# Performance work log

Hardware: AMD Instinct MI355X
Metric: run time of the kernel (lower is better)

Reference implementation:

```python
import math
import jax
import jax.numpy as jnp
from jax import lax
import numpy as np

D_MODEL = 1024
BATCH = 1
SEQ = 16384
DEPTH = 2
DEC_BATCH = 16
DEC_SEQ = 16
PAST_LEN = 4096

CHUNK = 64
D_MIX = 1024
HEAD_DIM = 64
A_HEADS = 8
A_PREV_CHUNKS = 8
REL_CLIP = 128
B_WIDTH = 256
CONV_WIDTH = 3
C_HEADS = 4
C_QK_DIM = 32
C_V_DIM = 64
C_WIDTH = 256
ROPE_DIMS = 8
ROPE_THETA = 500000.0
Q_BLOCK = 128
NORM_EPS = 1e-6
SUBLN_EPS = 1e-5
SPLITS = (512, 512, 512, 512, 256, 256, 256, 256, 256, 256, 256, 256)
D_IN_PROJ = 4096


def rmsnorm(x, g, eps=NORM_EPS):
    xf = x.astype(jnp.float32)
    y = xf * lax.rsqrt(jnp.mean(xf * xf, axis=-1, keepdims=True) + eps)
    return (y * g.astype(jnp.float32)).astype(x.dtype)


def split_projection(h, w_in):
    z = jnp.einsum('bsd,de->bse', h, w_in)
    bounds = np.cumsum(np.array(SPLITS))[:-1].tolist()
    return jnp.split(z, bounds, axis=-1)


def partial_rope(x, pos):
    half = ROPE_DIMS // 2
    inv_freq = ROPE_THETA ** (-jnp.arange(half, dtype=jnp.float32) * (2.0 / ROPE_DIMS))
    ang = pos.astype(jnp.float32)[:, None] * inv_freq[None, :]
    cos = jnp.cos(ang)[:, None, None, :]
    sin = jnp.sin(ang)[:, None, None, :]
    xr = x[..., :ROPE_DIMS].astype(jnp.float32)
    x1, x2 = xr[..., :half], xr[..., half:]
    rot = jnp.concatenate([x1 * cos - x2 * sin, x2 * cos + x1 * sin], axis=-1).astype(x.dtype)
    return jnp.concatenate([rot, x[..., ROPE_DIMS:]], axis=-1)


def rel_bias_lookup(table, dist):
    idx = jnp.clip(dist, -REL_CLIP, REL_CLIP) + REL_CLIP
    return table.astype(jnp.float32)[:, idx]


def band_attention_prompt(q, k, v, rel_bias):
    B, S, H, Dh = q.shape
    nc = S // CHUNK
    band = (A_PREV_CHUNKS + 1) * CHUNK
    pad = ((0, 0), (A_PREV_CHUNKS * CHUNK, 0), (0, 0), (0, 0))
    kp = jnp.pad(k, pad).reshape(B, nc + A_PREV_CHUNKS, CHUNK, H, Dh)
    vp = jnp.pad(v, pad).reshape(B, nc + A_PREV_CHUNKS, CHUNK, H, Dh)
    kb = jnp.concatenate([kp[:, j:j + nc] for j in range(A_PREV_CHUNKS + 1)], axis=2)
    vb = jnp.concatenate([vp[:, j:j + nc] for j in range(A_PREV_CHUNKS + 1)], axis=2)
    qc = q.reshape(B, nc, CHUNK, H, Dh)
    s = jnp.einsum('bcqhd,bckhd->bchqk', qc, kb).astype(jnp.float32) * (Dh ** -0.5)
    r = jnp.arange(band)
    dist = jnp.arange(CHUNK)[:, None] + A_PREV_CHUNKS * CHUNK - r[None, :]
    s = s + rel_bias_lookup(rel_bias, dist)[None, None]
    key_pos = jnp.arange(nc)[:, None] * CHUNK - A_PREV_CHUNKS * CHUNK + r[None, :]
    s = jnp.where((key_pos >= 0)[None, :, None, None, :], s, -jnp.inf)
    p = jax.nn.softmax(s, axis=-1).astype(v.dtype)
    o = jnp.einsum('bchqk,bckhd->bcqhd', p, vb)
    return o.reshape(B, S, H * Dh)


def band_attention_sample(q, k, v, cache_k, cache_v, rel_bias):
    B, T, H, Dh = q.shape
    W = cache_k.shape[1]
    kk = jnp.concatenate([cache_k, k], axis=1)
    vv = jnp.concatenate([cache_v, v], axis=1)
    s = jnp.einsum('bqhd,bkhd->bhqk', q, kk).astype(jnp.float32) * (Dh ** -0.5)
    dist = jnp.arange(T)[:, None] + W - jnp.arange(W + T)[None, :]
    s = s + rel_bias_lookup(rel_bias, dist)[None]
    p = jax.nn.softmax(s, axis=-1).astype(v.dtype)
    o = jnp.einsum('bhqk,bkhd->bqhd', p, vv)
    return o.reshape(B, T, H * Dh)


def causal_conv(up, w, T):
    out = up[:, 0:T] * w[0]
    for j in range(1, CONV_WIDTH):
        out = out + up[:, j:j + T] * w[j]
    return out


def diff_lambda(lq1, lk1, lq2, lk2, lam_init):
    f = lambda a: a.astype(jnp.float32)
    return jnp.exp(jnp.sum(f(lq1) * f(lk1))) - jnp.exp(jnp.sum(f(lq2) * f(lk2))) + lam_init


def diff_combine(s, lam, v):
    p = jax.nn.softmax(s, axis=-1)
    a = p[:, :, 0] - lam * p[:, :, 1]
    return jnp.einsum('bhqk,bkhe->bqhe', a.astype(v.dtype), v)


def diff_attention_prompt(q, k, v, lam):
    B, S, H, _, d = q.shape
    nb = S // Q_BLOCK
    q_blocks = jnp.moveaxis(q.reshape(B, nb, Q_BLOCK, H, 2, d), 1, 0)
    key_chunk = jnp.arange(S) // CHUNK

    def one_block(args):
        qb, bi = args
        q_chunk = (bi * Q_BLOCK + jnp.arange(Q_BLOCK)) // CHUNK
        s = jnp.einsum('bqhmd,bkhmd->bhmqk', qb, k).astype(jnp.float32) * (d ** -0.5)
        s = jnp.where((key_chunk[None, :] <= q_chunk[:, None])[None, None, None], s, -jnp.inf)
        return diff_combine(s, lam, v)

    o = lax.map(one_block, (q_blocks, jnp.arange(nb)))
    return jnp.moveaxis(o, 0, 1).reshape(B, S, H, -1)


def diff_attention_sample(q, k, v, cache_k, cache_v, lam):
    d = q.shape[-1]
    kk = jnp.concatenate([cache_k, k], axis=1)
    vv = jnp.concatenate([cache_v, v], axis=1)
    s = jnp.einsum('bqhmd,bkhmd->bhmqk', q, kk).astype(jnp.float32) * (d ** -0.5)
    return diff_combine(s, lam, vv)


def merge_branches(o_a, a_g, o_b, b_g, o_c, c_g, w_out):
    y = jnp.concatenate([o_a * jax.nn.silu(a_g), o_b * jax.nn.silu(b_g), o_c * jax.nn.silu(c_g)], axis=-1)
    return jnp.einsum('bse,ed->bsd', y, w_out)


def prompt_layer(x, g, w_in, w_out, rel_bias, conv_w, subln_g, lam, lam_init):
    B, S, _ = x.shape
    h = rmsnorm(x, g)
    a_q, a_k, a_v, a_g, b_b, b_c, b_h, b_g, c_q, c_k, c_v, c_g = split_projection(h, w_in)
    k = a_k.reshape(B, S, A_HEADS, HEAD_DIM)
    v = a_v.reshape(B, S, A_HEADS, HEAD_DIM)
    o_a = band_attention_prompt(a_q.reshape(B, S, A_HEADS, HEAD_DIM), k, v, rel_bias)
    keep = min(A_PREV_CHUNKS * CHUNK, S)
    up = jnp.pad(b_c * b_h, ((0, 0), (CONV_WIDTH - 1, 0), (0, 0)))
    o_b = b_b * causal_conv(up, conv_w, S)
    pos = jnp.arange(S)
    cq = partial_rope(c_q.reshape(B, S, C_HEADS, 2, C_QK_DIM), pos)
    ck = partial_rope(c_k.reshape(B, S, C_HEADS, 2, C_QK_DIM), pos)
    cv = c_v.reshape(B, S, C_HEADS, C_V_DIM)
    o = diff_attention_prompt(cq, ck, cv, lam)
    o_c = (rmsnorm(o, subln_g, SUBLN_EPS) * (1.0 - lam_init)).reshape(B, S, C_WIDTH)
    y = x + merge_branches(o_a, a_g, o_b, b_g, o_c, c_g, w_out)
    return y, (k[:, S - keep:], v[:, S - keep:], up[:, -(CONV_WIDTH - 1):], ck, cv)


def sample_layer(x, ca_k, ca_v, c_conv, cc_k, cc_v, g, w_in, w_out, rel_bias, conv_w, subln_g, lam, lam_init):
    B, T, _ = x.shape
    past = cc_k.shape[1]
    h = rmsnorm(x, g)
    a_q, a_k, a_v, a_g, b_b, b_c, b_h, b_g, c_q, c_k, c_v, c_g = split_projection(h, w_in)
    k = a_k.reshape(B, T, A_HEADS, HEAD_DIM)
    v = a_v.reshape(B, T, A_HEADS, HEAD_DIM)
    o_a = band_attention_sample(a_q.reshape(B, T, A_HEADS, HEAD_DIM), k, v, ca_k, ca_v, rel_bias)
    up = jnp.concatenate([c_conv, b_c * b_h], axis=1)
    o_b = b_b * causal_conv(up, conv_w, T)
    pos = past + jnp.arange(T)
    cq = partial_rope(c_q.reshape(B, T, C_HEADS, 2, C_QK_DIM), pos)
    ck = partial_rope(c_k.reshape(B, T, C_HEADS, 2, C_QK_DIM), pos)
    cv = c_v.reshape(B, T, C_HEADS, C_V_DIM)
    o = diff_attention_sample(cq, ck, cv, cc_k, cc_v, lam)
    o_c = (rmsnorm(o, subln_g, SUBLN_EPS) * (1.0 - lam_init)).reshape(B, T, C_WIDTH)
    y = x + merge_branches(o_a, a_g, o_b, b_g, o_c, c_g, w_out)
    return y, (k, v, up[:, -(CONV_WIDTH - 1):], ck, cv)


def setup_inputs(seed: int = 0) -> dict:
    key = jax.random.key(seed)
    ks = jax.random.split(key, 20)
    a_win = min(A_PREV_CHUNKS * CHUNK, PAST_LEN)

    def nrm(k, shape, scale=1.0):
        return scale * jax.random.normal(k, shape, dtype=jnp.float32)

    return {
        'x_prompt': nrm(ks[0], (BATCH, SEQ, D_MODEL)),
        'x_sample': nrm(ks[1], (DEC_BATCH, DEC_SEQ, D_MODEL)),
        'cache_a_k': nrm(ks[2], (DEPTH, DEC_BATCH, a_win, A_HEADS, HEAD_DIM)),
        'cache_a_v': nrm(ks[3], (DEPTH, DEC_BATCH, a_win, A_HEADS, HEAD_DIM)),
        'state_conv': nrm(ks[4], (DEPTH, DEC_BATCH, CONV_WIDTH - 1, B_WIDTH)),
        'cache_c_k': nrm(ks[5], (DEPTH, DEC_BATCH, PAST_LEN, C_HEADS, 2, C_QK_DIM)),
        'cache_c_v': nrm(ks[6], (DEPTH, DEC_BATCH, PAST_LEN, C_HEADS, C_V_DIM)),
        'norm_g': 1.0 + nrm(ks[7], (DEPTH, D_MODEL), 0.05),
        'w_in': nrm(ks[8], (DEPTH, D_MODEL, D_IN_PROJ), D_MODEL ** -0.5),
        'w_out': nrm(ks[9], (DEPTH, D_MIX, D_MODEL), D_MIX ** -0.5),
        'rel_bias': nrm(ks[10], (DEPTH, A_HEADS, 2 * REL_CLIP + 1), 0.2),
        'conv_w': nrm(ks[11], (DEPTH, CONV_WIDTH, B_WIDTH), CONV_WIDTH ** -0.5),
        'lam_q1': nrm(ks[12], (DEPTH, C_QK_DIM), 0.1),
        'lam_k1': nrm(ks[13], (DEPTH, C_QK_DIM), 0.1),
        'lam_q2': nrm(ks[14], (DEPTH, C_QK_DIM), 0.1),
        'lam_k2': nrm(ks[15], (DEPTH, C_QK_DIM), 0.1),
        'subln_g': 1.0 + nrm(ks[16], (DEPTH, C_V_DIM), 0.05),
        'final_g': 1.0 + nrm(ks[17], (D_MODEL,), 0.05),
    }


def reference(x_prompt, x_sample, cache_a_k, cache_a_v, state_conv, cache_c_k, cache_c_v,
              norm_g, w_in, w_out, rel_bias, conv_w, lam_q1, lam_k1, lam_q2, lam_k2, subln_g, final_g):
    xp, xs = x_prompt, x_sample
    p_ak, p_av, p_conv, p_ck, p_cv = [], [], [], [], []
    s_ak, s_av, s_conv, s_ck, s_cv = [], [], [], [], []
    for l in range(DEPTH):
        lam_init = 0.8 - 0.6 * math.exp(-0.3 * l)
        lam = diff_lambda(lam_q1[l], lam_k1[l], lam_q2[l], lam_k2[l], lam_init)
        xp, (ak, av, cs, ck, cv) = prompt_layer(xp, norm_g[l], w_in[l], w_out[l], rel_bias[l],
                                                conv_w[l], subln_g[l], lam, lam_init)
        p_ak.append(ak); p_av.append(av); p_conv.append(cs); p_ck.append(ck); p_cv.append(cv)
        xs, (ak, av, cs, ck, cv) = sample_layer(xs, cache_a_k[l], cache_a_v[l], state_conv[l],
                                                cache_c_k[l], cache_c_v[l], norm_g[l], w_in[l], w_out[l],
                                                rel_bias[l], conv_w[l], subln_g[l], lam, lam_init)
        s_ak.append(ak); s_av.append(av); s_conv.append(cs); s_ck.append(ck); s_cv.append(cv)
    y_prompt = rmsnorm(xp, final_g)
    y_sample = rmsnorm(xs, final_g)
    return (y_prompt, y_sample,
            jnp.stack(p_ak), jnp.stack(p_av), jnp.stack(p_conv), jnp.stack(p_ck), jnp.stack(p_cv),
            jnp.stack(s_ak), jnp.stack(s_av), jnp.stack(s_conv), jnp.stack(s_ck), jnp.stack(s_cv))
```

## Files before the change

### kernel.hip

```cpp
#include <hip/hip_runtime.h>
#include <hip/hip_cooperative_groups.h>
#include <cstdio>
#include <cstdint>
namespace cg = cooperative_groups;
namespace pg8 {
#define PG8_LAS __attribute__((address_space(3)))
typedef unsigned short bf16_t;
typedef short bf16x8 __attribute__((ext_vector_type(8)));
typedef float f32x4 __attribute__((ext_vector_type(4)));
typedef unsigned u32x4 __attribute__((ext_vector_type(4)));
constexpr int BM = 256, BK = 64, HALF = 128, HTB = HALF * BK * 2  , STAGE_BYTES = 8 * HTB, NXCD = 8, WGM = 8;

__host__ __device__ __forceinline__ int lds_byte(int r, int c) { const int st = (r >> 4) * 2 + (c >> 5), rr = r & 15, cc = c & 31, ob = rr * 64 + cc * 2; return st * 1024 + (ob ^ (((ob >> 9) & 1) << 5)); }
__host__ __device__ __forceinline__ void stage_rc(int b, int& R, int& C) { const int st = b / 1024, sb = b % 1024, swz = sb ^ (((sb >> 9) & 1) << 5); R = (st >> 1) * 16 + swz / 64; C = (st & 1) * 32 + (swz % 64) / 2; }
__host__ __device__ __forceinline__ int perm32(int rho) { const int n = rho >> 4, i = rho & 15; return 8 * (i >> 2) + 4 * n + (i & 3); }

struct Unit { int pm, pn; };
struct Gemm { const bf16_t* A; const bf16_t* Bt; int M, N, K; };

struct StaticOrder {
    int nM, nN, nwg, G, c;
    __host__ __device__ void init(int M, int N, int G_, int c_) { nM = M / BM; nN = N / BM; nwg = nM * nN; G = G_; c = c_; }
    __host__ __device__ bool next(int i, Unit& u) const {
        const long L = (long)i * G + c; if (L >= nwg) return false;
// ... 181 lines not shown
            if constexpr (SP2) {
            PG8_LDB(B0, 0, 0); PG8_LDB(B1, 0, 1); PG8_SCHED; PG8_LDA(At, 0, 0); PG8_STAGE(PG8_SA(1, 1), a1 + hstep, voffA);
            PG8_WAIT_V(8); PG8_WAIT_L(0); PG8_BAR; PG8_MMA(0, 0, At, B0); PG8_MMA(0, 1, At, B1); PG8_BAR; PG8_SCHED;
            PG8_LDA(At, 0, 1); PG8_STAGE(PG8_SB(0, 0), b2, voffB); PG8_STAGE(PG8_SB(0, 1), b2 + hstep, voffB); PG8_STAGE(PG8_SA(0, 0), a2, voffA);
            PG8_WAIT_V(8); PG8_WAIT_L(0); PG8_BAR; PG8_MMA(1, 0, At, B0); PG8_MMA(1, 1, At, B1); PG8_BAR; PG8_SCHED;
            PG8_LDB(B0, 1, 0); PG8_LDB(B1, 1, 1); PG8_SCHED; PG8_LDA(At, 1, 0); PG8_STAGE(PG8_SA(0, 1), a2 + hstep, voffA);
            PG8_WAIT_V(8); PG8_WAIT_L(0); PG8_BAR; PG8_MMA(0, 0, At, B0); PG8_MMA(0, 1, At, B1); PG8_BAR; PG8_SCHED;
            PG8_LDA(At, 1, 1); PG8_STAGE(PG8_SB(1, 0), b3, voffB); PG8_STAGE(PG8_SB(1, 1), b3 + hstep, voffB); PG8_STAGE(PG8_SA(1, 0), a3, voffA);
            PG8_WAIT_V(8); PG8_WAIT_L(0); PG8_BAR; PG8_MMA(1, 0, At, B0); PG8_MMA(1, 1, At, B1); PG8_BAR; PG8_SCHED;
            } else {
            PG8_LDB(B0, 0, 0); PG8_SCHED; PG8_LDA(At, 0, 0); PG8_STAGE(PG8_SA(1, 1), a1 + hstep, voffA);
            PG8_WAIT_L(8); PG8_BAR; PG8_WAIT_L(0); PG8_MMA(0, 0, At, B0); PG8_BAR; PG8_SCHED;
            PG8_LDB(B1, 0, 1); PG8_STAGE(PG8_SB(0, 0), b2, voffB);
            PG8_BAR; PG8_WAIT_L(0); PG8_MMA(0, 1, At, B1); PG8_BAR;
            PG8_LDA(At, 0, 1); PG8_STAGE(PG8_SA(0, 0), a2, voffA);
            PG8_BAR; PG8_WAIT_L(0); PG8_MMA(1, 0, At, B0); PG8_BAR; PG8_SCHED;
            PG8_STAGE(PG8_SB(0, 1), b2 + hstep, voffB);
            PG8_WAIT_V(6); PG8_BAR; PG8_MMA(1, 1, At, B1); PG8_BAR;
            PG8_LDB(B0, 1, 0); PG8_SCHED; PG8_LDA(At, 1, 0); PG8_STAGE(PG8_SA(0, 1), a2 + hstep, voffA);
            PG8_WAIT_L(8); PG8_BAR; PG8_WAIT_L(0); PG8_MMA(0, 0, At, B0); PG8_BAR; PG8_SCHED;
            PG8_LDB(B1, 1, 1); PG8_STAGE(PG8_SB(1, 0), b3, voffB);
            PG8_BAR; PG8_WAIT_L(0); PG8_MMA(0, 1, At, B1); PG8_BAR;
            PG8_LDA(At, 1, 1); PG8_STAGE(PG8_SA(1, 0), a3, voffA);
            PG8_BAR; PG8_WAIT_L(0); PG8_MMA(1, 0, At, B0); PG8_BAR; PG8_SCHED;
            PG8_STAGE(PG8_SB(1, 1), b3 + hstep, voffB);
            PG8_WAIT_V(6); PG8_BAR; PG8_MMA(1, 1, At, B1); PG8_BAR;
            }
        }
        if constexpr (ALIGN_EPI) { if (wr == 0) PG8_BAR; }
        if constexpr (!Epi::AFTER_DRAIN) { E(acc, cur, wr, wc, fr, fq); S.done(cur); }
        if (!has_next) break;
#pragma unroll
        for (int a = 0; a < 2; ++a)
#pragma unroll
            for (int b = 0; b < 2; ++b)
#pragma unroll
                for (int m = 0; m < 4; ++m)
#pragma unroll
                    for (int n = 0; n < 2; ++n) acc[a][b][m][n] = (f32x4){0.f, 0.f, 0.f, 0.f};
        cur = nxt; cA = nA; cB = nB; ++ui;
        if constexpr (ALIGN_EPI) { if (wr == 1) PG8_BAR; }
    }
    PG8_WAIT_V(0);
    if constexpr (!ALIGN_EPI) { if (wr == 0) PG8_BAR; }
    PG8_BAR;
    if constexpr (Epi::AFTER_DRAIN) { E.fused(acc, cur, wr, wc, fr, fq, lds, wid, lane); S.done(cur); }
#undef PG8_SA
#undef PG8_SB
#undef PG8_STAGE
#undef PG8_LDA
#undef PG8_LDB
#undef PG8_MMA
#undef PG8_WAIT_V
#undef PG8_WAIT_L
#undef PG8_BAR
#undef PG8_SCHED
}
}
#define LAS __attribute__((address_space(3)))
typedef unsigned short bf16_t;
typedef LAS unsigned char* ldsp;
typedef short bf16x8 __attribute__((ext_vector_type(8)));
typedef short s16x4 __attribute__((ext_vector_type(4)));
typedef float f32x16 __attribute__((ext_vector_type(16)));
typedef float f32x4 __attribute__((ext_vector_type(4)));
typedef float f32x2 __attribute__((ext_vector_type(2)));
typedef unsigned u32x4 __attribute__((ext_vector_type(4)));
typedef unsigned u32x2 __attribute__((ext_vector_type(2)));
typedef __bf16 bf16x2_t __attribute__((ext_vector_type(2)));
using pg8::ZLD; using pg8::MROWS; using pg8::NPROMPT; using pg8::LOG2E;
__device__ __forceinline__ int crow(int r, int hi) { return (r & 3) + 8 * (r >> 2) + 4 * hi; }
__device__ __forceinline__ unsigned cvtpk(float lo, float hi) { f32x2 v = {lo, hi}; bf16x2_t b = __builtin_convertvector(v, bf16x2_t); return __builtin_bit_cast(unsigned, b); }
__device__ __forceinline__ float bf_lo(unsigned w) { return __uint_as_float(w << 16); }
__device__ __forceinline__ float bf_hi(unsigned w) { return __uint_as_float(w & 0xffff0000u); }
__device__ __forceinline__ float xhalf_max(float m) { auto rr = __builtin_amdgcn_permlane32_swap(__float_as_uint(m), __float_as_uint(m), false, false); return fmaxf(__uint_as_float(rr[0]), __uint_as_float(rr[1])); }
__device__ __forceinline__ float xhalf_sum(float m) { auto rr = __builtin_amdgcn_permlane32_swap(__float_as_uint(m), __float_as_uint(m), false, false); return __uint_as_float(rr[0]) + __uint_as_float(rr[1]); }
__device__ __forceinline__ s16x4 vtr(ldsp p) { typedef short v4i16_t __attribute__((ext_vector_type(4))); return __builtin_bit_cast(s16x4, __builtin_amdgcn_ds_read_tr16_b64_v4i16((LAS v4i16_t*)p)); }
__device__ __forceinline__ float max3f(float a, float b, float c) { float r; asm("v_max3_f32 %0, %1, %2, %3" : "=v"(r) : "v"(a), "v"(b), "v"(c)); return r; }
__device__ __forceinline__ float max2f(float a, float b) { float r; asm("v_max_f32_e32 %0, %1, %2" : "=v"(r) : "v"(a), "v"(b)); return r; }
__device__ __forceinline__ float sum8_s(float acc, float a, float b, float c, float d, float e, float f, float g, float h) {
    asm("s_nop 0\n\tv_add_f32_e32 %0, %0, %1\n\tv_add_f32_e32 %0, %0, %2\n\tv_add_f32_e32 %0, %0, %3\n\tv_add_f32_e32 %0, %0, %4\n\tv_add_f32_e32 %0, %0, %5\n\tv_add_f32_e32 %0, %0, %6\n\tv_add_f32_e32 %0, %0, %7\n\tv_add_f32_e32 %0, %0, %8"
        : "+v"(acc) : "v"(a), "v"(b), "v"(c), "v"(d), "v"(e), "v"(f), "v"(g), "v"(h));
    return acc; }
__device__ __forceinline__ float fadd_s(float a, float b) { float r; asm("v_add_f32_e32 %0, %1, %2" : "=v"(r) : "v"(a), "v"(b)); return r; }
#define MFMA32(a, b, c) __builtin_amdgcn_mfma_f32_32x32x16_bf16((a), (b), (c), 0, 0, 0)

constexpr int KPITCH = 144, KT_BYTES = 64 * KPITCH, VT_BYTES = 8192, TILE_BYTES = KT_BYTES + VT_BYTES, BUF_BYTES = 2 * TILE_BYTES;
constexpr int COMB_OFF = 2 * BUF_BYTES, COMB_WAVE = 17408, TAB_OFF = COMB_OFF + 4 * COMB_WAVE, MISC_OFF = TAB_OFF + 1040, LDS_BYTES = 147456;
static_assert(MISC_OFF + 64 <= LDS_BYTES, "LDS map");
constexpr float NEG_BIG = -1.0e30f, THR = 8.0f;
struct AU {
    const bf16_t* q; int nq; int nt, ntc; const float* kc; const float* vc; int cp; const bf16_t* kz; const bf16_t* vz; int lastv; int nqg;
    int tlo0, thi0, tlo1, thi1; int qpos0, kpos0; const bf16_t* gate; bf16_t* y;
};
#ifndef ATTN_INL
#define ATTN_INL __forceinline__
#endif
template <int MODE  >
__device__ ATTN_INL void attn_unit(const AU& d, ldsp lds, float lam, float oml, const float* subg) {
    constexpr int NMAP = MODE == 0 ? 2 : 1, NSTEP = MODE == 0 ? 2 : 4;
    int tid_ = threadIdx.x; asm volatile("" : "+v"(tid_));
    const int tid = tid_, lane = tid & 63, wid = __builtin_amdgcn_readfirstlane(tid >> 6), qg = wid & 3, ks = wid >> 2, r32 = lane & 31, hi = lane >> 5;
    const int tlo = (qg >> 1) ? d.tlo1 : d.tlo0; int thi = (qg >> 1) ? d.thi1 : d.thi0; if (qg >= d.nqg) thi = -1;
    const LAS float* tab = (const LAS float*)(lds + TAB_OFF);
    bf16x8 qf[NMAP][NSTEP];
    { int qrow = 32 * qg + r32; if (qrow >= d.nq) qrow = d.nq - 1;
      const bf16_t* qp = d.q + (size_t)qrow * ZLD;
#pragma unroll
      for (int mp = 0; mp < NMAP; ++mp)
#pragma unroll
          for (int st = 0; st < NSTEP; ++st) qf[mp][st] = *(const bf16x8*)(qp + mp * 32 + st * 16 + hi * 8); }
    f32x16 O[NMAP][2]; float mref[NMAP], lsum[NMAP];
#pragma unroll
    for (int mp = 0; mp < NMAP; ++mp) { mref[mp] = 0.f; lsum[mp] = 0.f;
#pragma unroll
        for (int db = 0; db < 2; ++db)
#pragma unroll
            for (int i = 0; i < 16; ++i) O[mp][db][i] = 0.f; }
    const int lrow = tid >> 3, lch = tid & 7;
    const int kwoff = lrow * KPITCH + lch * 16, vwoff = (lch >> 2) * 4096 + lrow * 64 + (lch & 3) * 16;
    const int kroff = r32 * KPITCH + hi * 16;
    const int vroff = (4 * hi + ((lane & 15) >> 2)) * 64 + ((lane >> 4) & 1) * 32 + (lane & 3) * 8;
    u32x4 stK[2], stV[2];
    const int nit = (d.nt + 1) >> 1; bool started = false;
#define AT_ISSUE(IT) do { _Pragma("unroll") for (int i_ = 0; i_ < 2; ++i_) { const int t_ = 2 * (IT) + i_; if (t_ < d.nt && t_ >= d.ntc) { int r_ = lrow; if (t_ == d.nt - 1 && r_ >= d.lastv) r_ = d.lastv - 1; \
        const size_t off_ = ((size_t)(t_ - d.ntc) * 64 + r_) * ZLD + lch * 8; stK[i_] = *(const u32x4*)(d.kz + off_); stV[i_] = *(const u32x4*)(d.vz + off_); } } } while (0)
#define AT_WRITE(IT, BUF) do { _Pragma("unroll") for (int i_ = 0; i_ < 2; ++i_) { const int t_ = 2 * (IT) + i_; if (t_ < d.nt) { u32x4 kk_, vv_; if (t_ >= d.ntc) { kk_ = stK[i_]; vv_ = stV[i_]; } else { \
        const size_t off_ = ((size_t)t_ * 64 + lrow) * d.cp + lch * 8; const f32x4 a_ = *(const f32x4*)(d.kc + off_), b_ = *(const f32x4*)(d.kc + off_ + 4), c_ = *(const f32x4*)(d.vc + off_), e_ = *(const f32x4*)(d.vc + off_ + 4); \
        kk_ = (u32x4){cvtpk(a_[0], a_[1]), cvtpk(a_[2], a_[3]), cvtpk(b_[0], b_[1]), cvtpk(b_[2], b_[3])}; vv_ = (u32x4){cvtpk(c_[0], c_[1]), cvtpk(c_[2], c_[3]), cvtpk(e_[0], e_[1]), cvtpk(e_[2], e_[3])}; } \
        *(LAS u32x4*)((BUF) + i_ * TILE_BYTES + kwoff) = kk_; *(LAS u32x4*)((BUF) + i_ * TILE_BYTES + KT_BYTES + vwoff) = vv_; } } } while (0)
    AT_ISSUE(0);
    for (int it = 0; it < nit; ++it) {
        const ldsp buf = lds + (it & 1) * BUF_BYTES;
        AT_WRITE(it, buf);
        __builtin_amdgcn_s_waitcnt(0);
        __syncthreads();
        if (it + 1 < nit) AT_ISSUE(it + 1);
        const int t = 2 * it + ks;
        if (t >= tlo && t <= thi) {
            const ldsp Kt = buf + ks * TILE_BYTES, Vt = Kt + KT_BYTES;
            const int valid = (t == d.nt - 1) ? d.lastv : 64;
            f32x16 S0[NMAP], S1[NMAP];
#define AT_QK(MP) do { f32x16 negm_; _Pragma("unroll") for (int i = 0; i < 16; ++i) negm_[i] = -mref[MP]; \
                _Pragma("unroll") for (int st = 0; st < NSTEP; ++st) { \
                    const bf16x8 a0_ = *(const LAS bf16x8*)(Kt + kroff + ((MP) * 32 + st * 16) * 2); \
                    const bf16x8 a1_ = *(const LAS bf16x8*)(Kt + kroff + 32 * KPITCH + ((MP) * 32 + st * 16) * 2); \
                    if (st == 0) { S0[MP] = MFMA32(a0_, qf[MP][st], negm_); S1[MP] = MFMA32(a1_, qf[MP][st], negm_); } \
                    else { S0[MP] = MFMA32(a0_, qf[MP][st], S0[MP]); S1[MP] = MFMA32(a1_, qf[MP][st], S1[MP]); } } \
                if (MODE == 1) { const int qpos = d.qpos0 + 32 * qg + r32, kp0 = d.kpos0 + 64 * t; \
                    if (d.qpos0 + 32 * qg - (kp0 + 63) >= 128) { const float c = tab[256]; _Pragma("unroll") for (int i = 0; i < 16; ++i) { S0[MP][i] += c; S1[MP][i] += c; } } \
                    else { _Pragma("unroll") for (int i = 0; i < 16; ++i) { int dd = qpos - (kp0 + crow(i, hi)); int d0 = min(max(dd, -128), 128), d1 = min(max(dd - 32, -128), 128); S0[MP][i] += tab[d0 + 128]; S1[MP][i] += tab[d1 + 128]; } } } \
                if (valid < 64) { _Pragma("unroll") for (int i = 0; i < 16; ++i) { const int k = crow(i, hi); if (k >= valid) S0[MP][i] = NEG_BIG; if (k + 32 >= valid) S1[MP][i] = NEG_BIG; } } } while (0)
            AT_QK(0);
            if (NMAP == 2) AT_QK(NMAP - 1);
#pragma unroll
            for (int mp = 0; mp < NMAP; ++mp) {
                f32x16& s0 = S0[mp]; f32x16& s1 = S1[mp];
                float sa, sb;
#pragma nounroll
                for (int pass = 0;; ++pass) {
                    const bool do_max = !started || pass == 1;
                    if (pass == 1) AT_QK(mp);
                    if (do_max) {
                        asm volatile("s_nop 15\n\ts_nop 7" : "+v"(s0), "+v"(s1));
                        float ra = max3f(s0[0], s0[1], s1[0]), rb = max3f(s0[2], s0[3], s1[1]); ra = max3f(ra, s1[2], s1[3]);
#pragma unroll
                        for (int i = 4; i < 16; i += 4) { ra = max3f(ra, s0[i], s0[i + 1]); rb = max3f(rb, s0[i + 2], s0[i + 3]); ra = max3f(ra, s1[i], s1[i + 1]); rb = max3f(rb, s1[i + 2], s1[i + 3]); }
                        const float rm = xhalf_max(max2f(ra, rb));
                        const float dl = started ? fmaxf(rm, 0.f) : rm, al = started ? __builtin_amdgcn_exp2f(-dl) : 1.f;
                        mref[mp] += dl; lsum[mp] *= al;
#pragma unroll
                        for (int i = 0; i < 16; ++i) { s0[i] -= dl; s1[i] -= dl; }
#pragma unroll
                        for (int db = 0; db < 2; ++db)
#pragma unroll
                            for (int i = 0; i < 16; ++i) O[mp][db][i] *= al;
                    }
                    sa = 0.f; sb = 0.f;
#pragma unroll
                    for (int i = 0; i < 16; ++i) { s0[i] = __builtin_amdgcn_exp2f(s0[i]); s1[i] = __builtin_amdgcn_exp2f(s1[i]); }
#pragma unroll
                    for (int i = 0; i < 16; i += 8) { sa = sum8_s(sa, s0[i], s0[i + 1], s0[i + 2], s0[i + 3], s0[i + 4], s0[i + 5], s0[i + 6], s0[i + 7]); sb = sum8_s(sb, s1[i], s1[i + 1], s1[i + 2], s1[i + 3], s1[i + 4], s1[i + 5], s1[i + 6], s1[i + 7]); }
                    if (do_max || !__any(!(sa + sb <= 256.0f))) break;
                }
                lsum[mp] += sa + sb;
                s16x4 va[8], vb[8];
#pragma unroll
                for (int k4 = 0; k4 < 4; ++k4) { va[2 * k4] = vtr(Vt + vroff + k4 * 1024); va[2 * k4 + 1] = vtr(Vt + vroff + k4 * 1024 + 512); }
                __builtin_amdgcn_sched_barrier(0);
                bf16x8 Pf[4];
#pragma unroll
                for (int s = 0; s < 2; ++s) {
                    u32x4 w0 = {cvtpk(s0[8 * s], s0[8 * s + 1]), cvtpk(s0[8 * s + 2], s0[8 * s + 3]), cvtpk(s0[8 * s + 4], s0[8 * s + 5]), cvtpk(s0[8 * s + 6], s0[8 * s + 7])};
                    u32x4 w1 = {cvtpk(s1[8 * s], s1[8 * s + 1]), cvtpk(s1[8 * s + 2], s1[8 * s + 3]), cvtpk(s1[8 * s + 4], s1[8 * s + 5]), cvtpk(s1[8 * s + 6], s1[8 * s + 7])};
                    Pf[s] = __builtin_bit_cast(bf16x8, w0); Pf[2 + s] = __builtin_bit_cast(bf16x8, w1);
                }
                __builtin_amdgcn_sched_barrier(0);
#pragma unroll
                for (int k4 = 0; k4 < 4; ++k4) { vb[2 * k4] = vtr(Vt + vroff + 4096 + k4 * 1024); vb[2 * k4 + 1] = vtr(Vt + vroff + 4096 + k4 * 1024 + 512); }
#pragma unroll
                for (int k4 = 0; k4 < 4; ++k4) {
                    const s16x4 lo = va[2 * k4], hh = va[2 * k4 + 1];
                    const bf16x8 vf = {lo[0], lo[1], lo[2], lo[3], hh[0], hh[1], hh[2], hh[3]};
                    O[mp][0] = MFMA32(vf, Pf[k4], O[mp][0]);
                }
                __builtin_amdgcn_sched_barrier(0);
#pragma unroll
                for (int k4 = 0; k4 < 4; ++k4) {
                    const s16x4 lo = vb[2 * k4], hh = vb[2 * k4 + 1];
                    const bf16x8 vf = {lo[0], lo[1], lo[2], lo[3], hh[0], hh[1], hh[2], hh[3]};
                    O[mp][1] = MFMA32(vf, Pf[k4], O[mp][1]);
                }
            }
            started = true;
#undef AT_QK
        }
    }
#undef AT_ISSUE
#undef AT_WRITE
    __syncthreads();
    if (!started) {
#pragma unroll
        for (int mp = 0; mp < NMAP; ++mp) mref[mp] = NEG_BIG;
    }
    const ldsp cw = lds + COMB_OFF + qg * COMB_WAVE;
    if (ks == 1 && qg < d.nqg) {
#pragma unroll
        for (int mp = 0; mp < NMAP; ++mp) {
#pragma unroll
            for (int db = 0; db < 2; ++db)
#pragma unroll
                for (int i = 0; i < 16; ++i) *(LAS float*)(cw + ((mp * 2 + db) * 16 + i) * 256 + lane * 4) = O[mp][db][i];
            *(LAS float*)(cw + 16384 + (mp * 2) * 256 + lane * 4) = mref[mp]; *(LAS float*)(cw + 16384 + (mp * 2 + 1) * 256 + lane * 4) = lsum[mp];
        }
    }
    __syncthreads();
    if (ks == 0 && qg < d.nqg) {
        float linv[NMAP];
#pragma unroll
        for (int mp = 0; mp < NMAP; ++mp) {
            const float mb = *(const LAS float*)(cw + 16384 + (mp * 2) * 256 + lane * 4), lb = *(const LAS float*)(cw + 16384 + (mp * 2 + 1) * 256 + lane * 4);
            const float mt = fmaxf(mref[mp], mb), aa = __builtin_amdgcn_exp2f(mref[mp] - mt), ab = __builtin_amdgcn_exp2f(mb - mt);
            const float l = xhalf_sum(lsum[mp] * aa + lb * ab);
            linv[mp] = 1.0f / l;
#pragma unroll
            for (int db = 0; db < 2; ++db)
#pragma unroll
                for (int i = 0; i < 16; ++i) O[mp][db][i] = O[mp][db][i] * aa + *(const LAS float*)(cw + ((mp * 2 + db) * 16 + i) * 256 + lane * 4) * ab;
        }
        float fin = 1.f;
        if (MODE == 0) {
            const float i1 = linv[0], i2 = lam * linv[NMAP - 1]; float ss = 0.f;
#pragma unroll
            for (int db = 0; db < 2; ++db)
#pragma unroll
                for (int i = 0; i < 16; ++i) { const float o = O[0][db][i] * i1 - O[NMAP - 1][db][i] * i2; O[0][db][i] = o; ss += o * o; }
            ss = xhalf_sum(ss);
            fin = __builtin_amdgcn_rsqf(ss * (1.0f / 64.0f) + 1e-5f) * oml;
        } else fin = linv[0];
        const int row = 32 * qg + r32;
        if (row < d.nq) {
#pragma unroll
            for (int db = 0; db < 2; ++db)
#pragma unroll
                for (int g4 = 0; g4 < 4; ++g4) {
                    const int d0 = 32 * db + 8 * g4 + 4 * hi;
                    const u32x2 gw = *(const u32x2*)(d.gate + (size_t)row * ZLD + d0);
                    f32x4 sg = {1.f, 1.f, 1.f, 1.f}; if (MODE == 0) sg = *(const f32x4*)(subg + d0);
                    const float y0 = O[0][db][4 * g4] * fin * sg[0] * bf_lo(gw.x), y1 = O[0][db][4 * g4 + 1] * fin * sg[1] * bf_hi(gw.x);
                    const float y2 = O[0][db][4 * g4 + 2] * fin * sg[2] * bf_lo(gw.y), y3 = O[0][db][4 * g4 + 3] * fin * sg[3] * bf_hi(gw.y);
                    *(u32x2*)(d.y + (size_t)row * 1024 + d0) = (u32x2){cvtpk(y0, y1), cvtpk(y2, y3)};
                }
        }
    }
}
using namespace pg8;
constexpr size_t WS_CTL = WSO_CTL, CTL_BYTES = 1u << 20, WS_SSQ0 = WSO_SSQ0, WS_ROPE = WSO_ROPE, WS_WIN = WSO_WIN, WS_WOUT = WSO_WOUT, WS_XB = WSO_XB, WS_YMIX = WSO_YMIX, WS_X1 = WSO_X1, WS_Z = WSO_Z, WS_END = WSO_END;
static_assert((size_t)MROWS * 1024 * 2 <= 36u * (1u << 20) && (size_t)MROWS * 1024 * 4 <= 68u * (1u << 20) && (size_t)MROWS * 4096 * 2 <= 132u * (1u << 20), "ws map");
constexpr int CTL_Q0 = 0, CTL_SI = 64, CTL_SM = 128, CTL_SSQ1 = 16384, CTL_SSQ2 = 16384 + 32768;
static_assert((CTL_SSQ2 + MROWS) * 4 <= (int)CTL_BYTES, "ctl");
constexpr size_t O_Y = OO_Y, O_CONVP = OO_CONVP, O_CONVS = OO_CONVS, O_END = OO_END;
struct Args { const float* in[18]; float* out; unsigned char* ws; };

__device__ __forceinline__ float wave_sum(float v) {
#pragma unroll
    for (int o = 1; o < 64; o <<= 1) v += __shfl_xor(v, o);
    return v;
}
__device__ __forceinline__ unsigned f2bf(float f) { unsigned u = __builtin_bit_cast(unsigned, f); return (u + 0x7fffu + ((u >> 16) & 1u)) >> 16; }
__device__ __forceinline__ unsigned pk2(float lo, float hi) { return f2bf(lo) | (f2bf(hi) << 16); }
__device__ __forceinline__ void p0_transpose_item(const float* W, const float* g, int K, int N, bf16_t* WT, LAS float* scr, int item, int lane) {
    const int nblk = N / 32, kb = item / nblk, nb = item % nblk, k0 = 64 * kb, n0 = 32 * nb;
#pragma unroll 8
    for (int i = 0; i < 32; ++i) { const int kk = 2 * i + (lane >> 5); const float gs = g ? g[k0 + kk] : 1.f; scr[kk * 33 + (lane & 31)] = W[(size_t)(k0 + kk) * N + n0 + (lane & 31)] * gs; }
    asm volatile("s_waitcnt lgkmcnt(0)" ::: "memory");
    const int c = lane & 7;
// ... 6 lines not shown

__global__ void __launch_bounds__(512) fwd_megakernel(Args args) {
    extern __shared__ __attribute__((aligned(16))) unsigned char lds_raw[];
    cg::grid_group grid = cg::this_grid();
    const ldsp lds = (ldsp)lds_raw;
    const int tid = threadIdx.x, lane = tid & 63, wave = __builtin_amdgcn_readfirstlane(tid >> 6);
    const int G = gridDim.x, bx = blockIdx.x;
    unsigned char* ws = args.ws; float* out = args.out;
    unsigned* ctl = (unsigned*)(ws + WS_CTL);
    float* SSQ0 = (float*)(ws + WS_SSQ0); float* SSQ1 = (float*)ctl + CTL_SSQ1; float* SSQ2 = (float*)ctl + CTL_SSQ2;
    float* ROPE = (float*)(ws + WS_ROPE);
    bf16_t* WIN = (bf16_t*)(ws + WS_WIN); bf16_t* WOUT = (bf16_t*)(ws + WS_WOUT);
    bf16_t* XB = (bf16_t*)(ws + WS_XB); bf16_t* YMIX = (bf16_t*)(ws + WS_YMIX); float* X1 = (float*)(ws + WS_X1); bf16_t* Z = (bf16_t*)(ws + WS_Z);
    const float* x_p = args.in[0]; const float* x_s = args.in[1];

    {
        LAS float* scr = (LAS float*)(lds + wave * 16384);
        const int gw = bx * 8 + wave, NGW = G * 8;
        constexpr int I_IN = (1024 / 64) * (4096 / 32), I_OUT = (1024 / 64) * (1024 / 32), NITEMS = 2 * I_IN + 2 * I_OUT;
        for (int it = gw; it < NITEMS; it += NGW) {
            int r = it;
            if (r < 2 * I_IN) { const int l = r / I_IN; r -= l * I_IN; p0_transpose_item(args.in[8] + (size_t)l * 1024 * 4096, args.in[7] + l * 1024, 1024, 4096, WIN + (size_t)l * 4096 * 1024, scr, r, lane); }
            else { r -= 2 * I_IN; const int l = r / I_OUT; r -= l * I_OUT; p0_transpose_item(args.in[9] + (size_t)l * 1024 * 1024, nullptr, 1024, 1024, WOUT + (size_t)l * 1024 * 1024, scr, r, lane); }
        }
        for (int m = gw; m < MROWS; m += NGW) {
            const float* xr = (m < NPROMPT) ? x_p + (size_t)m * 1024 : x_s + (size_t)(m - NPROMPT) * 1024;
            f32x4 v[4]; float s = 0.f;
#pragma unroll
            for (int j = 0; j < 4; ++j) { v[j] = *((const f32x4*)xr + lane + 64 * j); s += (v[j][0] * v[j][0] + v[j][1] * v[j][1]) + (v[j][2] * v[j][2] + v[j][3] * v[j][3]); }
            s = wave_sum(s);
            if (lane == 0) SSQ0[m] = s;
#pragma unroll
            for (int j = 0; j < 4; ++j) *((u32x2*)(XB + (size_t)m * 1024) + lane + 64 * j) = (u32x2){cvtpk(v[j][0], v[j][1]), cvtpk(v[j][2], v[j][3])};
        }
        for (int e = bx * 512 + tid; e < MROWS * 4; e += G * 512) {
            const int row = e >> 2, i = e & 3; const int pos = (row < NPROMPT) ? row : 4096 + ((row - NPROMPT) & 15);
            const float invf = (i == 0) ? 1.0f : (i == 1 ? 0.037606030930863934f : (i == 2 ? 0.0014142135623730950f : 5.318295896944988e-05f));
            const float ang = (float)pos * invf;
            const double rev = (double)ang * 0.15915494309189535; const float fr = (float)(rev - __builtin_rint(rev));
            ROPE[(size_t)row * 8 + i] = __builtin_amdgcn_cosf(fr); ROPE[(size_t)row * 8 + 4 + i] = __builtin_amdgcn_sinf(fr);
        }
    }
    grid.sync();

    for (int l = 0; l < 2; ++l) {
        {
            pg8::Gemm g{XB, WIN + (size_t)l * 4096 * 1024, NPROMPT, 4096, 1024}; pg8::StaticOrder S; S.init(NPROMPT, 4096, G, bx);
            pg8::EpiIn E{ws, out, l};

#ifndef NO_GEMM1
            pg8::gemm_phase<pg8::EpiIn, pg8::StaticOrder, true, true>(lds, g, S, E);
#ifdef PROBE_P1X
            if (l == 0) { grid.sync(); pg8::gemm_phase<pg8::EpiIn, pg8::StaticOrder, true, true>(lds, g, S, E); }
#endif
#endif

        }
        grid.sync();
        {
            const float lam_init = (l == 0) ? 0.2f : 0.35550906759096927f;
            float d1 = 0.f, d2 = 0.f;
            for (int i = 0; i < 32; ++i) { d1 += args.in[12][l * 32 + i] * args.in[13][l * 32 + i]; d2 += args.in[14][l * 32 + i] * args.in[15][l * 32 + i]; }
            const float lam = __expf(d1) - __expf(d2) + lam_init, oml = 1.0f - lam_init;
            const float* subg = args.in[16] + l * 64;
            volatile LAS int* misc = (volatile LAS int*)(lds + MISC_OFF);
            constexpr int N_SI = 16, N_PC = 512, N_SC = 64, N_PA = 1024, N_SA = 128, N_CV = 130, N_SO = 4, N_TOT = N_SI + N_PC + N_SC + N_PA + N_SA + N_CV + N_SO;
            constexpr unsigned N_SMIX = N_SC + N_SA + 2;
#ifndef PROBE_P2X
#define PROBE_P2X 1
#endif
            for (int rep = 0; rep < ((l == 0) ? PROBE_P2X : 1); ++rep) {
            if (rep > 0) grid.sync();
            for (;;) {
                __syncthreads();
                if (tid == 0) misc[0] = (int)atomicAdd(ctl + CTL_Q0 + l + 2 * rep, 1u);
                __syncthreads();
                int ui = misc[0]; ui = __builtin_amdgcn_readfirstlane(ui);
                if (ui >= N_TOT) break;
                AU d; d.kc = nullptr; d.vc = nullptr; d.cp = 0; d.ntc = 0; d.lastv = 64; d.nqg = 4; d.tlo1 = 0; d.thi1 = -1; d.qpos0 = 0; d.kpos0 = 0;
                int kind;
                int idx = ui;
                if (idx < 16) kind = 5; else if (idx < 256) { kind = 0; idx -= 16; } else if (idx < 320) { kind = 1; idx -= 256; } else if (idx < 448) { kind = 3; idx -= 320; } else if (idx < 450) { kind = 4; idx = 128 + (idx - 448); }
                else if (idx < 454) { kind = 6; idx -= 450; } else if (idx < 726) { kind = 0; idx = 240 + (idx - 454); } else if (idx < 1750) { kind = 2; idx -= 726; } else { kind = 4; idx -= 1750; }
                const bool smp_unit = (kind == 1 || kind == 3 || (kind == 4 && idx >= 128));
                if (smp_unit || kind == 6) {
                    if (tid == 0) {
                        unsigned* cnt = ctl + (kind == 6 ? CTL_SM : CTL_SI) + l; const unsigned want = (kind == 6) ? N_SMIX : (unsigned)N_SI;
                        while (__hip_atomic_load(cnt, __ATOMIC_RELAXED, __HIP_MEMORY_SCOPE_AGENT) < want) __builtin_amdgcn_s_sleep(8);
                        __builtin_amdgcn_fence(__ATOMIC_ACQUIRE, "agent");
                        asm volatile("s_waitcnt vmcnt(0)" ::: "memory");
                    }
                    __syncthreads();
                }
                if (kind >= 5) {
                    if (kind == 5) { pg8::Gemm g{XB, WIN + (size_t)l * 4096 * 1024, MROWS, 4096, 1024}; pg8::OneUnit S{64, idx}; pg8::EpiIn E{ws, out, l};
                        pg8::gemm_phase<pg8::EpiIn, pg8::OneUnit, false, true>(lds, g, S, E); }
                    else { pg8::Gemm g{YMIX, WOUT + (size_t)l * 1024 * 1024, MROWS, 1024, 1024}; pg8::OneUnit S{64, idx}; pg8::EpiOut E{ws, x_p, x_s, l, args.in[17], out};
                        pg8::gemm_phase<pg8::EpiOut, pg8::OneUnit, false, true>(lds, g, S, E); }
                }
                else if (kind == 0) {
                    const int u = 127 - (idx >> 2), h = idx & 3; const size_t r0 = (size_t)128 * u;
                    d.q = Z + r0 * ZLD + 3072 + 64 * h; d.nq = 128; d.nt = 2 * u + 2; d.kz = Z + 3328 + 64 * h; d.vz = Z + 3584 + 64 * h;
                    d.tlo0 = 0; d.thi0 = d.nt - 2; d.tlo1 = 0; d.thi1 = d.nt - 1; d.gate = Z + r0 * ZLD + 3840 + 64 * h; d.y = YMIX + r0 * 1024 + 768 + 64 * h;

#ifndef NO_ATTN0
                    attn_unit<0>(d, lds, lam, oml, subg);
#endif

                } else if (kind == 1) {
                    const int b = idx >> 2, h = idx & 3; const size_t r0 = (size_t)NPROMPT + 16 * b;
                    d.q = Z + r0 * ZLD + 3072 + 64 * h; d.nq = 16; d.nt = 65; d.ntc = 64; d.cp = 256;
                    d.kc = args.in[5] + ((size_t)(l * 16 + b) * 4096) * 256 + 64 * h; d.vc = args.in[6] + ((size_t)(l * 16 + b) * 4096) * 256 + 64 * h;
                    d.kz = Z + r0 * ZLD + 3328 + 64 * h; d.vz = Z + r0 * ZLD + 3584 + 64 * h; d.lastv = 16; d.nqg = 1; d.tlo0 = 0; d.thi0 = 64;
                    d.gate = Z + r0 * ZLD + 3840 + 64 * h; d.y = YMIX + r0 * 1024 + 768 + 64 * h;

#ifndef NO_ATTN0
                    attn_unit<0>(d, lds, lam, oml, subg);
#endif

                } else if (kind == 2 || kind == 3) {
                    int h;
                    if (kind == 2) {
                        h = idx & 7; const int cp = idx >> 3, c0 = max(0, 2 * cp - 8); const size_t r0 = (size_t)128 * cp;
                        d.q = Z + r0 * ZLD + 64 * h; d.nq = 128; d.nt = 2 * cp + 2 - c0; d.kz = Z + (size_t)64 * c0 * ZLD + 512 + 64 * h; d.vz = Z + (size_t)64 * c0 * ZLD + 1024 + 64 * h;
                        d.tlo0 = 0; d.thi0 = 2 * cp - c0; d.tlo1 = max(0, 2 * cp + 1 - 8) - c0; d.thi1 = 2 * cp + 1 - c0; d.qpos0 = 128 * cp; d.kpos0 = 64 * c0;
                        d.gate = Z + r0 * ZLD + 1536 + 64 * h; d.y = YMIX + r0 * 1024 + 64 * h;
                    } else {
                        h = idx & 7; const int b = idx >> 3; const size_t r0 = (size_t)NPROMPT + 16 * b;
                        d.q = Z + r0 * ZLD + 64 * h; d.nq = 16; d.nt = 9; d.ntc = 8; d.cp = 512;
                        d.kc = args.in[2] + ((size_t)(l * 16 + b) * 512) * 512 + 64 * h; d.vc = args.in[3] + ((size_t)(l * 16 + b) * 512) * 512 + 64 * h;
                        d.kz = Z + r0 * ZLD + 512 + 64 * h; d.vz = Z + r0 * ZLD + 1024 + 64 * h; d.lastv = 16; d.nqg = 1; d.tlo0 = 0; d.thi0 = 8; d.qpos0 = 512; d.kpos0 = 0;
                        d.gate = Z + r0 * ZLD + 1536 + 64 * h; d.y = YMIX + r0 * 1024 + 64 * h;
                    }
                    if (tid < 257) ((LAS float*)(lds + TAB_OFF))[tid] = args.in[10][(size_t)(l * 8 + h) * 257 + tid] * LOG2E;

#ifndef NO_ATTN1
                    attn_unit<1>(d, lds, 0.f, 0.f, nullptr);
#endif

                } else {
                    int tq_ = threadIdx.x; asm volatile("" : "+v"(tq_));
                    const int c8 = (tq_ & 31) * 8, rr = tq_ >> 5;
                    const float* cw = args.in[11] + (size_t)l * 3 * 256 + c8;
                    float w0[8], w1[8], w2[8];
#pragma unroll
                    for (int j = 0; j < 8; ++j) { w0[j] = cw[j]; w1[j] = cw[256 + j]; w2[j] = cw[512 + j]; }
                    for (int g = 0; g < 8; ++g) {
                        const int row = 128 * idx + 16 * g + rr; const bool smp = row >= NPROMPT; const int t = smp ? ((row - NPROMPT) & 15) : row, b = (row - NPROMPT) >> 4;
                        const bf16_t* zr = Z + (size_t)row * ZLD;
                        float u0[8], u1[8], u2[8];
                        { const u32x4 c = *(const u32x4*)(zr + 2304 + c8), hh = *(const u32x4*)(zr + 2560 + c8);
#pragma unroll
                          for (int j = 0; j < 4; ++j) { u0[2 * j] = bf_lo(c[j]) * bf_lo(hh[j]); u0[2 * j + 1] = bf_hi(c[j]) * bf_hi(hh[j]); } }
                        if (t >= 1) { const u32x4 c = *(const u32x4*)(zr - ZLD + 2304 + c8), hh = *(const u32x4*)(zr - ZLD + 2560 + c8);
#pragma unroll
                          for (int j = 0; j < 4; ++j) { u1[2 * j] = bf_lo(c[j]) * bf_lo(hh[j]); u1[2 * j + 1] = bf_hi(c[j]) * bf_hi(hh[j]); } }
                        else if (smp) { const float* sp = args.in[4] + ((size_t)(l * 16 + b) * 2 + 1) * 256 + c8;
#pragma unroll
                          for (int j = 0; j < 8; ++j) u1[j] = sp[j]; }
                        else {
#pragma unroll
                          for (int j = 0; j < 8; ++j) u1[j] = 0.f; }
                        if (t >= 2) { const u32x4 c = *(const u32x4*)(zr - 2 * ZLD + 2304 + c8), hh = *(const u32x4*)(zr - 2 * ZLD + 2560 + c8);
#pragma unroll
                          for (int j = 0; j < 4; ++j) { u2[2 * j] = bf_lo(c[j]) * bf_lo(hh[j]); u2[2 * j + 1] = bf_hi(c[j]) * bf_hi(hh[j]); } }
                        else if (smp) { const float* sp = args.in[4] + ((size_t)(l * 16 + b) * 2 + t) * 256 + c8;
// ... 70 lines not shown
```

Measured before the change: 1.546 ms.

## Interleave second-map QK MFMAs and PV MFMAs with softmax exp work

Rewrites the differential-attention inner loop to software-pipeline its two maps. Map 1's QK MFMAs now interleave with map 0's exp2/sum, and map 0's PV MFMAs interleave with map 1's exp2/sum, with sched barriers enforcing the order. The lazy-rescale retry is restructured to recompute scores only when the threshold check fails. This aims to hide MFMA latency behind VALU work, at the cost of higher register pressure. Probe-repeat handling is also added to skip GEMM units on repeated passes.

New measurement: 1.446 ms. 6.5% less time.

```diff
diff --git a/kernel.hip b/kernel.hip
--- a/kernel.hip
+++ b/kernel.hip
@@ -287,6 +287,9 @@
     asm("s_nop 0\n\tv_add_f32_e32 %0, %0, %1\n\tv_add_f32_e32 %0, %0, %2\n\tv_add_f32_e32 %0, %0, %3\n\tv_add_f32_e32 %0, %0, %4\n\tv_add_f32_e32 %0, %0, %5\n\tv_add_f32_e32 %0, %0, %6\n\tv_add_f32_e32 %0, %0, %7\n\tv_add_f32_e32 %0, %0, %8"
         : "+v"(acc) : "v"(a), "v"(b), "v"(c), "v"(d), "v"(e), "v"(f), "v"(g), "v"(h));
     return acc; }
+__device__ __forceinline__ float sum4_s(float acc, float a, float b, float c, float d) {
+    asm("s_nop 0\n\tv_add_f32_e32 %0, %0, %1\n\tv_add_f32_e32 %0, %0, %2\n\tv_add_f32_e32 %0, %0, %3\n\tv_add_f32_e32 %0, %0, %4" : "+v"(acc) : "v"(a), "v"(b), "v"(c), "v"(d));
+    return acc; }
 __device__ __forceinline__ float fadd_s(float a, float b) { float r; asm("v_add_f32_e32 %0, %1, %2" : "=v"(r) : "v"(a), "v"(b)); return r; }
 #define MFMA32(a, b, c) __builtin_amdgcn_mfma_f32_32x32x16_bf16((a), (b), (c), 0, 0, 0)
 
@@ -356,67 +359,86 @@
                     if (d.qpos0 + 32 * qg - (kp0 + 63) >= 128) { const float c = tab[256]; _Pragma("unroll") for (int i = 0; i < 16; ++i) { S0[MP][i] += c; S1[MP][i] += c; } } \
                     else { _Pragma("unroll") for (int i = 0; i < 16; ++i) { int dd = qpos - (kp0 + crow(i, hi)); int d0 = min(max(dd, -128), 128), d1 = min(max(dd - 32, -128), 128); S0[MP][i] += tab[d0 + 128]; S1[MP][i] += tab[d1 + 128]; } } } \
                 if (valid < 64) { _Pragma("unroll") for (int i = 0; i < 16; ++i) { const int k = crow(i, hi); if (k >= valid) S0[MP][i] = NEG_BIG; if (k + 32 >= valid) S1[MP][i] = NEG_BIG; } } } while (0)
+#define AT_SLOW(MP) do { asm volatile("s_nop 15\n\ts_nop 7" : "+v"(S0[MP]), "+v"(S1[MP])); \
+                float ra_ = max3f(S0[MP][0], S0[MP][1], S1[MP][0]), rb_ = max3f(S0[MP][2], S0[MP][3], S1[MP][1]); ra_ = max3f(ra_, S1[MP][2], S1[MP][3]); \
+                _Pragma("unroll") for (int i = 4; i < 16; i += 4) { ra_ = max3f(ra_, S0[MP][i], S0[MP][i + 1]); rb_ = max3f(rb_, S0[MP][i + 2], S0[MP][i + 3]); ra_ = max3f(ra_, S1[MP][i], S1[MP][i + 1]); rb_ = max3f(rb_, S1[MP][i + 2], S1[MP][i + 3]); } \
+                const float rm_ = xhalf_max(max2f(ra_, rb_)); \
+                const float dl_ = started ? fmaxf(rm_, 0.f) : rm_, al_ = started ? __builtin_amdgcn_exp2f(-dl_) : 1.f; \
+                mref[MP] += dl_; lsum[MP] *= al_; \
+                _Pragma("unroll") for (int i = 0; i < 16; ++i) { S0[MP][i] -= dl_; S1[MP][i] -= dl_; } \
+                _Pragma("unroll") for (int db = 0; db < 2; ++db) _Pragma("unroll") for (int i = 0; i < 16; ++i) O[MP][db][i] *= al_; } while (0)
+#define AT_EXPSUM(MP) do { sa = 0.f; sb = 0.f; \
+                _Pragma("unroll") for (int i = 0; i < 16; ++i) { S0[MP][i] = __builtin_amdgcn_exp2f(S0[MP][i]); S1[MP][i] = __builtin_amdgcn_exp2f(S1[MP][i]); } \
+                _Pragma("unroll") for (int i = 0; i < 16; i += 8) { sa = sum8_s(sa, S0[MP][i], S0[MP][i + 1], S0[MP][i + 2], S0[MP][i + 3], S0[MP][i + 4], S0[MP][i + 5], S0[MP][i + 6], S0[MP][i + 7]); \
+                    sb = sum8_s(sb, S1[MP][i], S1[MP][i + 1], S1[MP][i + 2], S1[MP][i + 3], S1[MP][i + 4], S1[MP][i + 5], S1[MP][i + 6], S1[MP][i + 7]); } } while (0)
+#define AT_CVT(MP) do { _Pragma("unroll") for (int s_ = 0; s_ < 2; ++s_) { \
+                u32x4 w0_ = {cvtpk(S0[MP][8 * s_], S0[MP][8 * s_ + 1]), cvtpk(S0[MP][8 * s_ + 2], S0[MP][8 * s_ + 3]), cvtpk(S0[MP][8 * s_ + 4], S0[MP][8 * s_ + 5]), cvtpk(S0[MP][8 * s_ + 6], S0[MP][8 * s_ + 7])}; \
+                u32x4 w1_ = {cvtpk(S1[MP][8 * s_], S1[MP][8 * s_ + 1]), cvtpk(S1[MP][8 * s_ + 2], S1[MP][8 * s_ + 3]), cvtpk(S1[MP][8 * s_ + 4], S1[MP][8 * s_ + 5]), cvtpk(S1[MP][8 * s_ + 6], S1[MP][8 * s_ + 7])}; \
+                Pf[s_] = __builtin_bit_cast(bf16x8, w0_); Pf[2 + s_] = __builtin_bit_cast(bf16x8, w1_); } } while (0)
+#define AT_VF(J) ({ const s16x4 lo_ = vfr[2 * (J)], hh_ = vfr[2 * (J) + 1]; (bf16x8){lo_[0], lo_[1], lo_[2], lo_[3], hh_[0], hh_[1], hh_[2], hh_[3]}; })
+#define AT_VLOAD() do { _Pragma("unroll") for (int j_ = 0; j_ < 8; ++j_) { vfr[2 * j_] = vtr(Vt + vroff + (j_ & 1) * 4096 + (j_ >> 1) * 1024); vfr[2 * j_ + 1] = vtr(Vt + vroff + (j_ & 1) * 4096 + (j_ >> 1) * 1024 + 512); } } while (0)
+#define SBAR() __builtin_amdgcn_sched_barrier(0)
+            float sa, sb; bf16x8 Pf[4]; s16x4 vfr[16];
             AT_QK(0);
-            if (NMAP == 2) AT_QK(NMAP - 1);
-#pragma unroll
-            for (int mp = 0; mp < NMAP; ++mp) {
-                f32x16& s0 = S0[mp]; f32x16& s1 = S1[mp];
-                float sa, sb;
-#pragma nounroll
-                for (int pass = 0;; ++pass) {
-                    const bool do_max = !started || pass == 1;
-                    if (pass == 1) AT_QK(mp);
-                    if (do_max) {
-                        asm volatile("s_nop 15\n\ts_nop 7" : "+v"(s0), "+v"(s1));
-                        float ra = max3f(s0[0], s0[1], s1[0]), rb = max3f(s0[2], s0[3], s1[1]); ra = max3f(ra, s1[2], s1[3]);
-#pragma unroll
-                        for (int i = 4; i < 16; i += 4) { ra = max3f(ra, s0[i], s0[i + 1]); rb = max3f(rb, s0[i + 2], s0[i + 3]); ra = max3f(ra, s1[i], s1[i + 1]); rb = max3f(rb, s1[i + 2], s1[i + 3]); }
-                        const float rm = xhalf_max(max2f(ra, rb));
-                        const float dl = started ? fmaxf(rm, 0.f) : rm, al = started ? __builtin_amdgcn_exp2f(-dl) : 1.f;
-                        mref[mp] += dl; lsum[mp] *= al;
-#pragma unroll
-                        for (int i = 0; i < 16; ++i) { s0[i] -= dl; s1[i] -= dl; }
-#pragma unroll
-                        for (int db = 0; db < 2; ++db)
-#pragma unroll
-                            for (int i = 0; i < 16; ++i) O[mp][db][i] *= al;
-                    }
-                    sa = 0.f; sb = 0.f;
-#pragma unroll
-                    for (int i = 0; i < 16; ++i) { s0[i] = __builtin_amdgcn_exp2f(s0[i]); s1[i] = __builtin_amdgcn_exp2f(s1[i]); }
-#pragma unroll
-                    for (int i = 0; i < 16; i += 8) { sa = sum8_s(sa, s0[i], s0[i + 1], s0[i + 2], s0[i + 3], s0[i + 4], s0[i + 5], s0[i + 6], s0[i + 7]); sb = sum8_s(sb, s1[i], s1[i + 1], s1[i + 2], s1[i + 3], s1[i + 4], s1[i + 5], s1[i + 6], s1[i + 7]); }
-                    if (do_max || !__any(!(sa + sb <= 256.0f))) break;
-                }
-                lsum[mp] += sa + sb;
-                s16x4 va[8], vb[8];
-#pragma unroll
-                for (int k4 = 0; k4 < 4; ++k4) { va[2 * k4] = vtr(Vt + vroff + k4 * 1024); va[2 * k4 + 1] = vtr(Vt + vroff + k4 * 1024 + 512); }
-                __builtin_amdgcn_sched_barrier(0);
-                bf16x8 Pf[4];
-#pragma unroll
-                for (int s = 0; s < 2; ++s) {
-                    u32x4 w0 = {cvtpk(s0[8 * s], s0[8 * s + 1]), cvtpk(s0[8 * s + 2], s0[8 * s + 3]), cvtpk(s0[8 * s + 4], s0[8 * s + 5]), cvtpk(s0[8 * s + 6], s0[8 * s + 7])};
-                    u32x4 w1 = {cvtpk(s1[8 * s], s1[8 * s + 1]), cvtpk(s1[8 * s + 2], s1[8 * s + 3]), cvtpk(s1[8 * s + 4], s1[8 * s + 5]), cvtpk(s1[8 * s + 6], s1[8 * s + 7])};
-                    Pf[s] = __builtin_bit_cast(bf16x8, w0); Pf[2 + s] = __builtin_bit_cast(bf16x8, w1);
-                }
-                __builtin_amdgcn_sched_barrier(0);
-#pragma unroll
-                for (int k4 = 0; k4 < 4; ++k4) { vb[2 * k4] = vtr(Vt + vroff + 4096 + k4 * 1024); vb[2 * k4 + 1] = vtr(Vt + vroff + 4096 + k4 * 1024 + 512); }
-#pragma unroll
-                for (int k4 = 0; k4 < 4; ++k4) {
-                    const s16x4 lo = va[2 * k4], hh = va[2 * k4 + 1];
-                    const bf16x8 vf = {lo[0], lo[1], lo[2], lo[3], hh[0], hh[1], hh[2], hh[3]};
-                    O[mp][0] = MFMA32(vf, Pf[k4], O[mp][0]);
-                }
-                __builtin_amdgcn_sched_barrier(0);
-#pragma unroll
-                for (int k4 = 0; k4 < 4; ++k4) {
-                    const s16x4 lo = vb[2 * k4], hh = vb[2 * k4 + 1];
-                    const bf16x8 vf = {lo[0], lo[1], lo[2], lo[3], hh[0], hh[1], hh[2], hh[3]};
-                    O[mp][1] = MFMA32(vf, Pf[k4], O[mp][1]);
-                }
+            if (!started) AT_SLOW(0);
+            if (NMAP == 2) {
+                constexpr int M1 = NMAP - 1;
+                bf16x8 kf1[4]; f32x16 negm1;
+#pragma unroll
+                for (int st = 0; st < 2; ++st) { kf1[2 * st] = *(const LAS bf16x8*)(Kt + kroff + (32 + st * 16) * 2); kf1[2 * st + 1] = *(const LAS bf16x8*)(Kt + kroff + 32 * KPITCH + (32 + st * 16) * 2); }
+#pragma unroll
+                for (int i = 0; i < 16; ++i) negm1[i] = -mref[M1];
+                sa = 0.f; sb = 0.f;
+                SBAR();
+#pragma unroll
+                for (int g = 0; g < 4; ++g) {
+                    if (g == 0) S0[M1] = MFMA32(kf1[0], qf[M1][0], negm1); else if (g == 1) S1[M1] = MFMA32(kf1[1], qf[M1][0], negm1);
+                    else if (g == 2) S0[M1] = MFMA32(kf1[2], qf[M1][1], S0[M1]); else S1[M1] = MFMA32(kf1[3], qf[M1][1], S1[M1]);
+                    SBAR();
+#pragma unroll
+                    for (int i = 4 * g; i < 4 * g + 4; ++i) { S0[0][i] = __builtin_amdgcn_exp2f(S0[0][i]); S1[0][i] = __builtin_amdgcn_exp2f(S1[0][i]); }
+                    if (g & 1) sb = sum8_s(sb, S0[0][4 * g], S0[0][4 * g + 1], S0[0][4 * g + 2], S0[0][4 * g + 3], S1[0][4 * g], S1[0][4 * g + 1], S1[0][4 * g + 2], S1[0][4 * g + 3]);
+                    else sa = sum8_s(sa, S0[0][4 * g], S0[0][4 * g + 1], S0[0][4 * g + 2], S0[0][4 * g + 3], S1[0][4 * g], S1[0][4 * g + 1], S1[0][4 * g + 2], S1[0][4 * g + 3]);
+                    SBAR();
+                }
+                if (valid < 64) {
+#pragma unroll
+                    for (int i = 0; i < 16; ++i) { const int k = crow(i, hi); if (k >= valid) S0[M1][i] = NEG_BIG; if (k + 32 >= valid) S1[M1][i] = NEG_BIG; } }
+            } else AT_EXPSUM(0);
+            if (started && __any(!(sa + sb <= 256.0f))) { AT_QK(0); AT_SLOW(0); AT_EXPSUM(0); }
+            lsum[0] += sa + sb;
+            AT_VLOAD();
+            AT_CVT(0);
+            if (NMAP == 2) {
+                constexpr int M1 = NMAP - 1;
+                if (!started) AT_SLOW(M1);
+                sa = 0.f; sb = 0.f;
+                SBAR();
+#pragma unroll
+                for (int j = 0; j < 8; ++j) {
+                    O[0][j & 1] = MFMA32(AT_VF(j), Pf[j >> 1], O[0][j & 1]);
+                    SBAR();
+                    S0[M1][2 * j] = __builtin_amdgcn_exp2f(S0[M1][2 * j]); S0[M1][2 * j + 1] = __builtin_amdgcn_exp2f(S0[M1][2 * j + 1]);
+                    S1[M1][2 * j] = __builtin_amdgcn_exp2f(S1[M1][2 * j]); S1[M1][2 * j + 1] = __builtin_amdgcn_exp2f(S1[M1][2 * j + 1]);
+                    if (j & 1) sb = sum4_s(sb, S0[M1][2 * j], S0[M1][2 * j + 1], S1[M1][2 * j], S1[M1][2 * j + 1]); else sa = sum4_s(sa, S0[M1][2 * j], S0[M1][2 * j + 1], S1[M1][2 * j], S1[M1][2 * j + 1]);
+                    SBAR();
+                }
+                if (started && __any(!(sa + sb <= 256.0f))) { AT_QK(M1); AT_SLOW(M1); AT_EXPSUM(M1); }
+                lsum[M1] += sa + sb;
+                AT_CVT(M1);
+                SBAR();
+#pragma unroll
+                for (int j = 0; j < 8; ++j) O[M1][j & 1] = MFMA32(AT_VF(j), Pf[j >> 1], O[M1][j & 1]);
+            } else {
+#pragma unroll
+                for (int j = 0; j < 8; ++j) O[0][j & 1] = MFMA32(AT_VF(j), Pf[j >> 1], O[0][j & 1]);
             }
+#undef AT_SLOW
+#undef AT_EXPSUM
+#undef AT_CVT
+#undef AT_VF
+#undef AT_VLOAD
+#undef SBAR
             started = true;
 #undef AT_QK
         }
@@ -589,6 +611,10 @@
                 int idx = ui;
                 if (idx < 16) kind = 5; else if (idx < 256) { kind = 0; idx -= 16; } else if (idx < 320) { kind = 1; idx -= 256; } else if (idx < 448) { kind = 3; idx -= 320; } else if (idx < 450) { kind = 4; idx = 128 + (idx - 448); }
                 else if (idx < 454) { kind = 6; idx -= 450; } else if (idx < 726) { kind = 0; idx = 240 + (idx - 454); } else if (idx < 1750) { kind = 2; idx -= 726; } else { kind = 4; idx -= 1750; }
+#ifdef PROBE_ONLY_KIND
+                if (rep > 0 && kind != PROBE_ONLY_KIND) continue;
+#endif
+                if (rep > 0 && kind >= 5) continue;
                 const bool smp_unit = (kind == 1 || kind == 3 || (kind == 4 && idx >= 128));
                 if (smp_unit || kind == 6) {
                     if (tid == 0) {
```
